# Performance work log

Hardware: AMD Instinct MI355X
Metric: run time of the kernel (lower is better)

Reference implementation:

```python
"""Two layers of a chunk-causal hybrid streaming encoder (Hymba-style parallel head groups),
run for a group of first-chunk requests and a group of later-chunk requests with shared weights.

Layer (pre-RMSNorm, plain residual adds, macaron):
  h = x + 1/2 * SwiGLU_1(RMSNorm(x))
  h = h + W_out [ A(xn) | B(xn) | C(xn) ],  xn = RMSNorm(h), all groups read xn through ONE W_in
  h = h + 1/2 * SwiGLU_2(RMSNorm(h))
final RMSNorm after the last layer.
  A: short gated conv     y = B_g * dwconv3(C_g * h)            (768 ch, 8 groups of 96)
  B: Conformer conv       GLU -> causal dwconv31 (+bias) -> LayerNorm -> swish   (768 ch, 8 groups of 96)
  C: multi-scale pooling  trailing means over 2/4/8/16 frames minus token, per-group linear, per-channel scale
                          (512 ch, 4 groups of 128)
  The final pointwise maps of A and B are the corresponding row blocks of the shared W_out.

Inputs:
  x_prompt      (BATCH, SEQ, D_MODEL)        positions 0..SEQ-1, no history
  x_sample      (DEC_BATCH, DEC_SEQ, D_MODEL) positions PAST_LEN..PAST_LEN+DEC_SEQ-1
  cache_conv_a  (DEPTH, DEC_BATCH, 2, D_A)   last 2 conv inputs (C_g*h) of mixer A
  cache_conv_b  (DEPTH, DEC_BATCH, 30, D_B)  last 30 GLU outputs of mixer B
  cache_pool    (DEPTH, DEC_BATCH, 15, D_C)  last 15 pooling inputs of mixer C
  then the weights.
Outputs (tuple):
  y_prompt (BATCH, SEQ, D_MODEL), y_sample (DEC_BATCH, DEC_SEQ, D_MODEL),
  new_conv_a_prompt (DEPTH, BATCH, 2, D_A), new_conv_b_prompt (DEPTH, BATCH, 30, D_B),
  new_pool_prompt (DEPTH, BATCH, 15, D_C),
  new_conv_a_sample (DEPTH, DEC_BATCH, 2, D_A), new_conv_b_sample (DEPTH, DEC_BATCH, 30, D_B),
  new_pool_sample (DEPTH, DEC_BATCH, 15, D_C)
"""
import jax, jax.numpy as jnp
from jax import lax
import numpy as np

D_MODEL = 2048
BATCH = 2
SEQ = 8192
DEPTH = 2
DEC_BATCH = 8
DEC_SEQ = 64
PAST_LEN = 1024

D_MIX = D_MODEL
D_A = 768
D_B = 768
D_C = 512
K_A = 3
K_B = 31
POOL_WINDOWS = (2, 4, 8, 16)
N_POOL_GROUPS = len(POOL_WINDOWS)
POOL_GROUP = D_C // N_POOL_GROUPS
POOL_PAD = max(POOL_WINDOWS) - 1
D_FF = 5632
D_IN = 3 * D_A + 2 * D_B + D_C
IN_SPLITS = tuple(np.cumsum([D_A, D_A, D_A, D_B, D_B])[:].tolist())
EPS = 1e-6


def _rms(x, g):
    x32 = x.astype(jnp.float32)
    y = x32 * lax.rsqrt(jnp.mean(x32 * x32, axis=-1, keepdims=True) + EPS)
    return (y * g.astype(jnp.float32)).astype(x.dtype)


def _layernorm(x, g, b):
    x32 = x.astype(jnp.float32)
    mu = jnp.mean(x32, axis=-1, keepdims=True)
    xc = x32 - mu
    var = jnp.mean(xc * xc, axis=-1, keepdims=True)
    y = xc * lax.rsqrt(var + EPS) * g.astype(jnp.float32) + b.astype(jnp.float32)
    return y.astype(x.dtype)


def _swiglu(x, wg, wu, wd):
    return (jax.nn.silu(x @ wg) * (x @ wu)) @ wd


def _causal_dwconv(buf, u, w):
    """buf (B, K-1, C) previous inputs, u (B, L, C), w (K, C) -> y (B, L, C), new buf (B, K-1, C)."""
    k, c = w.shape
    full = jnp.concatenate([buf.astype(u.dtype), u], axis=1)
    y = lax.conv_general_dilated(full, w[:, None, :].astype(u.dtype), window_strides=(1,),
                                 padding='VALID', dimension_numbers=('NWC', 'WIO', 'NWC'),
                                 feature_group_count=c)
    return y, full[:, full.shape[1] - (k - 1):]


def _pool_mixer(buf, u, pos0, pool_w, pool_scale):
    """Trailing multi-scale mean (cumulative-sum form) minus token, per-group linear, per-channel scale."""
    bsz, seq_len, _ = u.shape
    full = jnp.concatenate([buf.astype(u.dtype), u], axis=1)
    f32 = full.astype(jnp.float32)
    cs = jnp.concatenate([jnp.zeros((bsz, 1, D_C), jnp.float32), lax.cumsum(f32, axis=1)], axis=1)
    pos = pos0 + jnp.arange(seq_len)
    end = cs[:, POOL_PAD + 1:POOL_PAD + 1 + seq_len]
    means = []
    for g, w in enumerate(POOL_WINDOWS):
        sl = slice(g * POOL_GROUP, (g + 1) * POOL_GROUP)
        s = end[:, :, sl] - cs[:, POOL_PAD + 1 - w:POOL_PAD + 1 - w + seq_len, sl]
        cnt = jnp.minimum(pos + 1, w).astype(jnp.float32)[None, :, None]
        means.append(s / cnt)
    d = (jnp.concatenate(means, axis=-1) - u.astype(jnp.float32)).astype(u.dtype)
    d = d.reshape(bsz, seq_len, N_POOL_GROUPS, POOL_GROUP)
    y = jnp.einsum('blgc,gcd->blgd', d, pool_w).reshape(bsz, seq_len, D_C) * pool_scale
    return y, full[:, full.shape[1] - POOL_PAD:]


def _mixer(xn, buf_a, buf_b, buf_p, pos0, w_in, conv_a_w, conv_b_w, conv_b_bias,
           ln_b_gain, ln_b_bias, pool_w, pool_scale, w_out):
    z = xn @ w_in
    h_a, b_a, c_a, glu_a, glu_g, u_p = jnp.split(z, IN_SPLITS, axis=-1)
    conv_a, nbuf_a = _causal_dwconv(buf_a, c_a * h_a, conv_a_w)
    y_a = b_a * conv_a
    v = glu_a * jax.nn.sigmoid(glu_g)
    conv_b, nbuf_b = _causal_dwconv(buf_b, v, conv_b_w)
    y_b = jax.nn.silu(_layernorm(conv_b + conv_b_bias, ln_b_gain, ln_b_bias))
    y_c, nbuf_p = _pool_mixer(buf_p, u_p, pos0, pool_w, pool_scale)
    out = jnp.concatenate([y_a, y_b, y_c], axis=-1) @ w_out
    return out, nbuf_a, nbuf_b, nbuf_p


def _trunk(x, bufs_a, bufs_b, bufs_p, pos0, ffn1_norm, ffn1_wg, ffn1_wu, ffn1_wd, mix_norm, w_in,
           conv_a_w, conv_b_w, conv_b_bias, ln_b_gain, ln_b_bias, pool_w, pool_scale, w_out,
           ffn2_norm, ffn2_wg, ffn2_wu, ffn2_wd, final_norm):
    h = x
    new_a, new_b, new_p = [], [], []
    for l in range(DEPTH):
        h = h + 0.5 * _swiglu(_rms(h, ffn1_norm[l]), ffn1_wg[l], ffn1_wu[l], ffn1_wd[l])
        m, na, nb, npool = _mixer(_rms(h, mix_norm[l]), bufs_a[l], bufs_b[l], bufs_p[l], pos0,
                                  w_in[l], conv_a_w[l], conv_b_w[l], conv_b_bias[l],
                                  ln_b_gain[l], ln_b_bias[l], pool_w[l], pool_scale[l], w_out[l])
        h = h + m
        h = h + 0.5 * _swiglu(_rms(h, ffn2_norm[l]), ffn2_wg[l], ffn2_wu[l], ffn2_wd[l])
        new_a.append(na)
        new_b.append(nb)
        new_p.append(npool)
    return _rms(h, final_norm), jnp.stack(new_a), jnp.stack(new_b), jnp.stack(new_p)


def setup_inputs(seed: int = 0) -> dict:
    key = jax.random.key(seed)
    ks = jax.random.split(key, 32)
    f = jnp.float32
    nrm = lambda k, shape, s: jax.random.normal(k, shape, f) * s
    return {
        "x_prompt": nrm(ks[0], (BATCH, SEQ, D_MODEL), 1.0),
        "x_sample": nrm(ks[1], (DEC_BATCH, DEC_SEQ, D_MODEL), 1.0),
        "cache_conv_a": nrm(ks[2], (DEPTH, DEC_BATCH, K_A - 1, D_A), 1.0),
        "cache_conv_b": nrm(ks[3], (DEPTH, DEC_BATCH, K_B - 1, D_B), 1.0),
        "cache_pool": nrm(ks[4], (DEPTH, DEC_BATCH, POOL_PAD, D_C), 1.0),
        "ffn1_norm": 1.0 + nrm(ks[5], (DEPTH, D_MODEL), 0.01),
        "ffn1_wg": nrm(ks[6], (DEPTH, D_MODEL, D_FF), D_MODEL ** -0.5),
        "ffn1_wu": nrm(ks[7], (DEPTH, D_MODEL, D_FF), D_MODEL ** -0.5),
        "ffn1_wd": nrm(ks[8], (DEPTH, D_FF, D_MODEL), D_FF ** -0.5),
        "mix_norm": 1.0 + nrm(ks[9], (DEPTH, D_MODEL), 0.01),
        "w_in": nrm(ks[10], (DEPTH, D_MODEL, D_IN), D_MODEL ** -0.5),
        "conv_a_w": nrm(ks[11], (DEPTH, K_A, D_A), K_A ** -0.5),
        "conv_b_w": nrm(ks[12], (DEPTH, K_B, D_B), K_B ** -0.5),
        "conv_b_bias": nrm(ks[13], (DEPTH, D_B), 0.02),
        "ln_b_gain": 1.0 + nrm(ks[14], (DEPTH, D_B), 0.01),
        "ln_b_bias": nrm(ks[15], (DEPTH, D_B), 0.02),
        "pool_w": nrm(ks[16], (DEPTH, N_POOL_GROUPS, POOL_GROUP, POOL_GROUP), POOL_GROUP ** -0.5),
        "pool_scale": 1.0 + nrm(ks[17], (DEPTH, D_C), 0.1),
        "w_out": nrm(ks[18], (DEPTH, D_MIX, D_MODEL), D_MIX ** -0.5),
        "ffn2_norm": 1.0 + nrm(ks[19], (DEPTH, D_MODEL), 0.01),
        "ffn2_wg": nrm(ks[20], (DEPTH, D_MODEL, D_FF), D_MODEL ** -0.5),
        "ffn2_wu": nrm(ks[21], (DEPTH, D_MODEL, D_FF), D_MODEL ** -0.5),
        "ffn2_wd": nrm(ks[22], (DEPTH, D_FF, D_MODEL), D_FF ** -0.5),
        "final_norm": 1.0 + nrm(ks[23], (D_MODEL,), 0.01),
    }


def reference(x_prompt, x_sample, cache_conv_a, cache_conv_b, cache_pool, ffn1_norm, ffn1_wg,
              ffn1_wu, ffn1_wd, mix_norm, w_in, conv_a_w, conv_b_w, conv_b_bias, ln_b_gain,
              ln_b_bias, pool_w, pool_scale, w_out, ffn2_norm, ffn2_wg, ffn2_wu, ffn2_wd, final_norm):
    weights = (ffn1_norm, ffn1_wg, ffn1_wu, ffn1_wd, mix_norm, w_in, conv_a_w, conv_b_w, conv_b_bias,
               ln_b_gain, ln_b_bias, pool_w, pool_scale, w_out, ffn2_norm, ffn2_wg, ffn2_wu, ffn2_wd,
               final_norm)
    bp = x_prompt.shape[0]
    dt = x_prompt.dtype
    zero_a = jnp.zeros((DEPTH, bp, K_A - 1, D_A), dt)
    zero_b = jnp.zeros((DEPTH, bp, K_B - 1, D_B), dt)
    zero_p = jnp.zeros((DEPTH, bp, POOL_PAD, D_C), dt)
    y_prompt, new_a_p, new_b_p, new_pool_p = _trunk(x_prompt, zero_a, zero_b, zero_p, 0, *weights)
    y_sample, new_a_s, new_b_s, new_pool_s = _trunk(x_sample, cache_conv_a, cache_conv_b, cache_pool,
                                                     PAST_LEN, *weights)
    return (y_prompt, y_sample, new_a_p, new_b_p, new_pool_p, new_a_s, new_b_s, new_pool_s)
```

## Files before the change

kernel.hip:

```cpp
#include <hip/hip_runtime.h>
#include <hip/hip_cooperative_groups.h>
#include <cstdio>
#include <cstdint>
namespace cg = cooperative_groups;

#define LAS __attribute__((address_space(3)))
typedef unsigned short bf16_t;
typedef short bf16x8 __attribute__((ext_vector_type(8)));
typedef float f32x4 __attribute__((ext_vector_type(4)));
typedef float f32x2 __attribute__((ext_vector_type(2)));
typedef unsigned u32x4 __attribute__((ext_vector_type(4)));
typedef unsigned u32x2 __attribute__((ext_vector_type(2)));

constexpr int DM = 2048, DFF = 5632, DIN = 4352, DA = 768, DB = 768, DC = 512;
constexpr int MP = 16384, MS = 512, MT = MP + MS;
constexpr float EPS = 1e-6f;
constexpr size_t MiB = 1u << 20;
constexpr size_t WS_SS = 0, WS_W = 1 * MiB, W_LAYER = 157 * MiB;
constexpr size_t W_GU1 = 0, W_D1 = 44 * MiB, W_IN = 66 * MiB, W_OUT = 83 * MiB, W_GU2 = 91 * MiB, W_D2 = 135 * MiB;
constexpr size_t WS_HB = 315 * MiB, WS_ACT = 381 * MiB, WS_CAT = 563 * MiB, WS_SLAB = 629 * MiB, WS_SSP = 645 * MiB, WS_END = 648 * MiB;
constexpr int OFF_A_P = 34603008, OFF_B_P = OFF_A_P + 6144, OFF_P_P = OFF_B_P + 92160, OFF_A_S = OFF_P_P + 30720, OFF_B_S = OFF_A_S + 24576, OFF_P_S = OFF_B_S + 368640;
#ifndef REP_GU
#define REP_GU 1
#endif
// ... 76 lines not shown
struct EpiScaleBf16 {
    static constexpr bool PERM = true, AFTER_DRAIN = false, PREF = true;
    bf16_t* O; int ldc; const float* ss;
    __device__ __forceinline__ void prefetch(const Unit& u, int wr, int fr, float (&sv)[8]) const {
        const int row0 = u.pm * BM + wr * 64 + fr;
#pragma unroll
        for (int ai = 0; ai < 2; ++ai)
#pragma unroll
            for (int m = 0; m < 4; ++m) sv[ai * 4 + m] = ss[row0 + ai * HALF + m * 16];
    }
    __device__ __forceinline__ void operator()(const f32x4 (&acc)[2][2][4][2], const Unit& u, int wr, int wc, int fr, int fq, const float (&sv)[8]) const {
        const int row0 = u.pm * BM + wr * 64 + fr, col0 = u.pn * BM + wc * 32 + 8 * fq;
#pragma unroll
        for (int ai = 0; ai < 2; ++ai)
#pragma unroll
            for (int m = 0; m < 4; ++m) {
                const int row = row0 + ai * HALF + m * 16;
                const float rinv = __builtin_amdgcn_rsqf(sv[ai * 4 + m] * (1.f / DM) + EPS);
                bf16_t* rowp = O + (size_t)row * ldc + col0;
#pragma unroll
                for (int bj = 0; bj < 2; ++bj) { const f32x4 v0 = acc[ai][bj][m][0] * rinv, v1 = acc[ai][bj][m][1] * rinv;
                    u32x4 w; w.x = cvt_pk_bf16(v0[0], v0[1]); w.y = cvt_pk_bf16(v0[2], v0[3]); w.z = cvt_pk_bf16(v1[0], v1[1]); w.w = cvt_pk_bf16(v1[2], v1[3]);
                    *(u32x4*)(rowp + bj * HALF) = w; }
            }
    }
};
struct EpiResid {
    static constexpr bool PERM = true, AFTER_DRAIN = false, PREF = false;
    bf16_t* hb; float* ssn; float scale;
    __device__ __forceinline__ void prefetch(const Unit&, int, int, float (&)[8]) const {}
    __device__ __forceinline__ void operator()(const f32x4 (&acc)[2][2][4][2], const Unit& u, int wr, int wc, int fr, int fq, const float (&)[8]) const {
        const int row0 = u.pm * BM + wr * 64 + fr, col0 = u.pn * BM + wc * 32 + 8 * fq;
        bf16_t* bp0 = hb + (size_t)row0 * DM + col0;
#pragma unroll
        for (int ai = 0; ai < 2; ++ai) {
            u32x4 b[4][2];
#pragma unroll
            for (int m = 0; m < 4; ++m)
#pragma unroll
                for (int bj = 0; bj < 2; ++bj) b[m][bj] = *(const u32x4*)(bp0 + (size_t)(ai * HALF + m * 16) * DM + bj * HALF);
#pragma unroll
            for (int m = 0; m < 4; ++m) {
                const int row = row0 + ai * HALF + m * 16;
                float s = 0.f;
#pragma unroll
                for (int bj = 0; bj < 2; ++bj) { const u32x4 bb = b[m][bj];
                    const f32x4 b0 = (f32x4){bf_lo(bb.x), bf_hi(bb.x), bf_lo(bb.y), bf_hi(bb.y)}, b1 = (f32x4){bf_lo(bb.z), bf_hi(bb.z), bf_lo(bb.w), bf_hi(bb.w)};
                    const f32x4 h0 = b0 + acc[ai][bj][m][0] * scale, h1 = b1 + acc[ai][bj][m][1] * scale;
                    u32x4 w; w.x = cvt_pk_bf16(h0[0], h0[1]); w.y = cvt_pk_bf16(h0[2], h0[3]); w.z = cvt_pk_bf16(h1[0], h1[1]); w.w = cvt_pk_bf16(h1[2], h1[3]);
                    *(u32x4*)(bp0 + (size_t)(ai * HALF + m * 16) * DM + bj * HALF) = w;
                    const f32x4 r0 = (f32x4){bf_lo(w.x), bf_hi(w.x), bf_lo(w.y), bf_hi(w.y)}, r1 = (f32x4){bf_lo(w.z), bf_hi(w.z), bf_lo(w.w), bf_hi(w.w)};
                    s += (r0[0] * r0[0] + r0[1] * r0[1]) + (r0[2] * r0[2] + r0[3] * r0[3]) + (r1[0] * r1[0] + r1[1] * r1[1]) + (r1[2] * r1[2] + r1[3] * r1[3]); }
                s += __shfl_xor(s, 16); s += __shfl_xor(s, 32);
                if (fq == 0) ssn[(size_t)row * 32 + u.pn * 4 + wc] = s;
            }
            asm volatile("" ::: "memory");
        }
    }
};

struct SplitOrder {
    int c, kslice;
    __device__ __forceinline__ bool next(int i, Unit& u) const {
        if (i != 0 || c >= 64) return false;
        u.pm = 64 + (c & 1); u.pn = (c >> 1) & 7; u.kb = (c >> 4) * kslice; return true;
    }
    __device__ __forceinline__ void a_ready(const Unit&) const {}
    __device__ __forceinline__ void done(const Unit&) const {}
};
struct EpiSlab {
    static constexpr bool PERM = true, AFTER_DRAIN = false;
    static constexpr bool PREF = false;
    float* slab; float scale; int kslice;
    __device__ __forceinline__ void prefetch(const Unit&, int, int, float (&)[8]) const {}
    __device__ __forceinline__ void operator()(const f32x4 (&acc)[2][2][4][2], const Unit& u, int wr, int wc, int fr, int fq, const float (&)[8]) const {
        const int row0 = (u.pm - 64) * BM + wr * 64 + fr, col0 = u.pn * BM + wc * 32 + 8 * fq;
        float* sp = slab + (size_t)(u.kb / kslice) * (MS * DM);
#pragma unroll
        for (int ai = 0; ai < 2; ++ai)
#pragma unroll
            for (int m = 0; m < 4; ++m) { float* rp = sp + (size_t)(row0 + ai * HALF + m * 16) * DM + col0;
#pragma unroll
                for (int bj = 0; bj < 2; ++bj)
#pragma unroll
                    for (int n = 0; n < 2; ++n) *(f32x4*)(rp + bj * HALF + n * 4) = acc[ai][bj][m][n] * scale; }
    }
};

template <class Epi, class Sched, bool ALIGN_EPI = false, bool SP2 = false>
// ... 7 lines not shown
        voffA[i] = (unsigned)(R * K + C) * 2u; voffB[i] = (unsigned)(Rb * K + C) * 2u; }
    const size_t kstep = (size_t)(BK * 2);
    const size_t hstep = (size_t)HALF * K * 2;
    const size_t tstep = 2 * hstep;
    const unsigned ldsw = (unsigned)wid * 1024u;
    const int aoff = lds_byte(wr * 64 + fr, fq * 8), boff = lds_byte(wc * 32 + fr, fq * 8);
#define PG8_SA(b, h) (((b) * 2 + (h)) * HTB)
#define PG8_SB(b, h) ((4 + (b) * 2 + (h)) * HTB)
#define PG8_STAGE(bufoff, gbase, voff) do { _Pragma("unroll") for (int _i = 0; _i < 2; ++_i) \
        __builtin_amdgcn_global_load_lds((const unsigned*)((const char*)(gbase) + (voff)[_i]), (LAS unsigned*)(lds + (bufoff) + ldsw + _i * 8192), 16, 0, 0); } while (0)
#define PG8_LDA(dst, b, h) do { _Pragma("unroll") for (int m = 0; m < 4; ++m) _Pragma("unroll") for (int k = 0; k < 2; ++k) dst[m][k] = *(const LAS bf16x8*)(lds + PG8_SA(b, h) + aoff + m * 2048 + k * 1024); } while (0)
#define PG8_LDB(dst, b, h) do { _Pragma("unroll") for (int n = 0; n < 2; ++n) _Pragma("unroll") for (int k = 0; k < 2; ++k) dst[n][k] = *(const LAS bf16x8*)(lds + PG8_SB(b, h) + boff + n * 2048 + k * 1024); } while (0)
#define PG8_MMA(ai, bj, At, Bt) do { __builtin_amdgcn_s_setprio(1); _Pragma("unroll") for (int m = 0; m < 4; ++m) _Pragma("unroll") for (int n = 0; n < 2; ++n) _Pragma("unroll") for (int k = 0; k < 2; ++k) \
        acc[ai][bj][m][n] = __builtin_amdgcn_mfma_f32_16x16x32_bf16(Bt[n][k], At[m][k], acc[ai][bj][m][n], 0, 0, 0); __builtin_amdgcn_s_setprio(0); } while (0)
#define PG8_WAIT_V(n) asm volatile("s_waitcnt vmcnt(" #n ")" ::: "memory")
#define PG8_WAIT_L(n) asm volatile("s_waitcnt lgkmcnt(" #n ")" ::: "memory")
#define PG8_BAR __builtin_amdgcn_s_barrier()
#define PG8_SCHED __builtin_amdgcn_sched_barrier(0)
    Unit cur, nxt; int ui = 0;
    if (!S.next(0, cur)) return;
    f32x4 acc[2][2][4][2];
#pragma unroll
    for (int a = 0; a < 2; ++a)
#pragma unroll
        for (int b = 0; b < 2; ++b)
#pragma unroll
            for (int m = 0; m < 4; ++m)
#pragma unroll
                for (int n = 0; n < 2; ++n) acc[a][b][m][n] = (f32x4){0.f, 0.f, 0.f, 0.f};
    bf16x8 At[4][2], B0[2][2], B1[2][2];
    const char* cA = (const char*)g.A + (size_t)cur.pm * tstep + cur.kb; const char* cB = (const char*)g.Bt + (size_t)cur.pn * tstep + cur.kb;
    S.a_ready(cur);
    float sv[8];
    if constexpr (Epi::PREF) E.prefetch(cur, wr, fr, sv);
    if constexpr (SP2) {
        PG8_STAGE(PG8_SB(0, 0), cB, voffB); PG8_STAGE(PG8_SB(0, 1), cB + hstep, voffB); PG8_STAGE(PG8_SA(0, 0), cA, voffA); PG8_STAGE(PG8_SA(0, 1), cA + hstep, voffA);
        if (wr == 1) PG8_BAR;
        PG8_WAIT_V(2); PG8_BAR;
        PG8_STAGE(PG8_SB(1, 0), cB + kstep, voffB); PG8_STAGE(PG8_SA(1, 0), cA + kstep, voffA); PG8_STAGE(PG8_SB(1, 1), cB + hstep + kstep, voffB);
        PG8_WAIT_V(6); PG8_BAR;
    } else {
        PG8_STAGE(PG8_SB(0, 0), cB, voffB); PG8_STAGE(PG8_SA(0, 0), cA, voffA); PG8_STAGE(PG8_SB(0, 1), cB + hstep, voffB); PG8_STAGE(PG8_SA(0, 1), cA + hstep, voffA);
        if (wr == 1) PG8_BAR;
        PG8_WAIT_V(4); PG8_BAR;
        PG8_STAGE(PG8_SB(1, 0), cB + kstep, voffB); PG8_STAGE(PG8_SA(1, 0), cA + kstep, voffA); PG8_STAGE(PG8_SB(1, 1), cB + hstep + kstep, voffB);
        PG8_WAIT_V(6); PG8_BAR;
    }
    for (;;) {
        const bool has_next = S.next(ui + 1, nxt);
        const char* nA = has_next ? (const char*)g.A + (size_t)nxt.pm * tstep + nxt.kb : cA; const char* nB = has_next ? (const char*)g.Bt + (size_t)nxt.pn * tstep + nxt.kb : cB;
        for (int t = 0; t < nt; t += 2) {
            const bool last = (t == nt - 2);
            const char* a1 = cA + (size_t)(t + 1) * kstep;
            const char* a2 = last ? nA : cA + (size_t)(t + 2) * kstep; const char* b2 = last ? nB : cB + (size_t)(t + 2) * kstep;
            const char* a3 = a2 + kstep; const char* b3 = b2 + kstep;
            if (last && has_next) S.a_ready(nxt);
            if constexpr (SP2) {
            PG8_LDB(B0, 0, 0); PG8_LDB(B1, 0, 1); PG8_SCHED; PG8_LDA(At, 0, 0); PG8_STAGE(PG8_SA(1, 1), a1 + hstep, voffA);
            PG8_WAIT_V(8); PG8_WAIT_L(0); PG8_BAR; PG8_MMA(0, 0, At, B0); PG8_MMA(0, 1, At, B1); PG8_BAR; PG8_SCHED;
            PG8_LDA(At, 0, 1); PG8_STAGE(PG8_SB(0, 0), b2, voffB); PG8_STAGE(PG8_SB(0, 1), b2 + hstep, voffB); PG8_STAGE(PG8_SA(0, 0), a2, voffA);
            PG8_WAIT_V(8); PG8_WAIT_L(0); PG8_BAR; PG8_MMA(1, 0, At, B0); PG8_MMA(1, 1, At, B1); PG8_BAR; PG8_SCHED;
            PG8_LDB(B0, 1, 0); PG8_LDB(B1, 1, 1); PG8_SCHED; PG8_LDA(At, 1, 0); PG8_STAGE(PG8_SA(0, 1), a2 + hstep, voffA);
            PG8_WAIT_V(8); PG8_WAIT_L(0); PG8_BAR; PG8_MMA(0, 0, At, B0); PG8_MMA(0, 1, At, B1); PG8_BAR; PG8_SCHED;
            PG8_LDA(At, 1, 1); PG8_STAGE(PG8_SB(1, 0), b3, voffB); PG8_STAGE(PG8_SB(1, 1), b3 + hstep, voffB); PG8_STAGE(PG8_SA(1, 0), a3, voffA);
            PG8_WAIT_V(8); PG8_WAIT_L(0); PG8_BAR; PG8_MMA(1, 0, At, B0); PG8_MMA(1, 1, At, B1); PG8_BAR; PG8_SCHED;
            } else {
            PG8_LDB(B0, 0, 0); PG8_SCHED; PG8_LDA(At, 0, 0); PG8_STAGE(PG8_SA(1, 1), a1 + hstep, voffA);
            PG8_WAIT_L(8); PG8_BAR; PG8_WAIT_L(0); PG8_MMA(0, 0, At, B0); PG8_BAR; PG8_SCHED;
            PG8_LDB(B1, 0, 1); PG8_STAGE(PG8_SB(0, 0), b2, voffB);
            PG8_BAR; PG8_WAIT_L(0); PG8_MMA(0, 1, At, B1); PG8_BAR;
            PG8_LDA(At, 0, 1); PG8_STAGE(PG8_SA(0, 0), a2, voffA);
            PG8_BAR; PG8_WAIT_L(0); PG8_MMA(1, 0, At, B0); PG8_BAR; PG8_SCHED;
            PG8_STAGE(PG8_SB(0, 1), b2 + hstep, voffB);
            PG8_WAIT_V(6); PG8_BAR; PG8_MMA(1, 1, At, B1); PG8_BAR;
            PG8_LDB(B0, 1, 0); PG8_SCHED; PG8_LDA(At, 1, 0); PG8_STAGE(PG8_SA(0, 1), a2 + hstep, voffA);
            PG8_WAIT_L(8); PG8_BAR; PG8_WAIT_L(0); PG8_MMA(0, 0, At, B0); PG8_BAR; PG8_SCHED;
            PG8_LDB(B1, 1, 1); PG8_STAGE(PG8_SB(1, 0), b3, voffB);
            PG8_BAR; PG8_WAIT_L(0); PG8_MMA(0, 1, At, B1); PG8_BAR;
            PG8_LDA(At, 1, 1); PG8_STAGE(PG8_SA(1, 0), a3, voffA);
            PG8_BAR; PG8_WAIT_L(0); PG8_MMA(1, 0, At, B0); PG8_BAR; PG8_SCHED;
            PG8_STAGE(PG8_SB(1, 1), b3 + hstep, voffB);
            PG8_WAIT_V(6); PG8_BAR; PG8_MMA(1, 1, At, B1); PG8_BAR;
            }
        }
        if constexpr (ALIGN_EPI) { if (wr == 0) PG8_BAR; }
        if constexpr (!Epi::AFTER_DRAIN) { E(acc, cur, wr, wc, fr, fq, sv); S.done(cur); }
        if (!has_next) break;
#pragma unroll
        for (int a = 0; a < 2; ++a)
#pragma unroll
            for (int b = 0; b < 2; ++b)
#pragma unroll
                for (int m = 0; m < 4; ++m)
#pragma unroll
                    for (int n = 0; n < 2; ++n) acc[a][b][m][n] = (f32x4){0.f, 0.f, 0.f, 0.f};
        cur = nxt; cA = nA; cB = nB; ++ui;
        if constexpr (Epi::PREF) E.prefetch(cur, wr, fr, sv);
        if constexpr (ALIGN_EPI) { if (wr == 1) PG8_BAR; }
    }
    PG8_WAIT_V(0);
    if constexpr (!ALIGN_EPI) { if (wr == 0) PG8_BAR; }
    PG8_BAR;
#undef PG8_SA
#undef PG8_SB
#undef PG8_STAGE
#undef PG8_LDA
#undef PG8_LDB
#undef PG8_MMA
#undef PG8_WAIT_V
#undef PG8_WAIT_L
#undef PG8_BAR
#undef PG8_SCHED
}
}

struct Params { const float* in[24]; float* out; unsigned char* ws; };
enum { I_XP = 0, I_XS, I_CA, I_CB, I_CP, I_N1, I_WG1, I_WU1, I_WD1, I_NM, I_WIN, I_CAW, I_CBW, I_CBB, I_LNG, I_LNB, I_PW, I_PS, I_WOUT, I_N2, I_WG2, I_WU2, I_WD2, I_NF };

__device__ __forceinline__ void tr_item(const float* W, int N, const float* gk, bf16_t* WT, int ldk, int drow0, int k0, int n0, LAS float* scr, int lane) {
    const int l16 = lane & 15, kq = lane >> 4;
    f32x4 v[16];
#pragma unroll
    for (int i = 0; i < 16; ++i) v[i] = *(const f32x4*)(W + (size_t)(k0 + 4 * i + kq) * N + n0 + 4 * l16);
    if (gk) {
#pragma unroll
        for (int i = 0; i < 16; ++i) v[i] = v[i] * gk[k0 + 4 * i + kq]; }
#pragma unroll
    for (int i = 0; i < 16; ++i) { LAS float* d = scr + (4 * i + kq) * 65 + 4 * l16; d[0] = v[i][0]; d[1] = v[i][1]; d[2] = v[i][2]; d[3] = v[i][3]; }
    LDS_WAIT(); asm volatile("" ::: "memory");
    const int c = lane & 7;
#pragma unroll
    for (int j = 0; j < 8; ++j) { const int n = (lane >> 3) + 8 * j; const LAS float* s = scr + (8 * c) * 65 + n;
        u32x4 o; o.x = cvt_pk_bf16(s[0 * 65], s[1 * 65]); o.y = cvt_pk_bf16(s[2 * 65], s[3 * 65]); o.z = cvt_pk_bf16(s[4 * 65], s[5 * 65]); o.w = cvt_pk_bf16(s[6 * 65], s[7 * 65]);
        *(u32x4*)(WT + (size_t)(drow0 + n) * ldk + k0 + 8 * c) = o; }
    LDS_WAIT(); asm volatile("" ::: "memory");
}

__device__ __forceinline__ void prologue(const Params& p, LAS unsigned char* lds, int G) {
    const int tid = threadIdx.x, lane = tid & 63, wave = __builtin_amdgcn_readfirstlane(tid >> 6);
    const int gw = blockIdx.x * 8 + wave, NGW = G * 8;
    float* ss = (float*)(p.ws + WS_SS);
    for (int i = blockIdx.x * 512 + tid; i < 6 * MT; i += G * 512) ss[MT + i] = 0.f;
    for (int b = blockIdx.x; b < 256; b += G) {
        const int layer = b >> 7, g = (b >> 5) & 3, n0 = (b & 31) * 64;
        LAS float* Bs = (LAS float*)lds;
        LAS float* As = (LAS float*)(lds + 32768);
        const float* wo = p.in[I_WOUT] + (size_t)layer * DM * DM + (size_t)(1536 + g * 128) * DM + n0;
        const float* ps = p.in[I_PS] + layer * DC + g * 128;
        const float* pw = p.in[I_PW] + (size_t)(layer * 4 + g) * 128 * 128;
#pragma unroll
        for (int i = 0; i < 4; ++i) { const int e = (i * 512 + tid) * 4, d = e >> 6, n = e & 63; const f32x4 v = *(const f32x4*)(wo + (size_t)d * DM + n) * ps[d]; *(LAS f32x4*)(Bs + d * 64 + n) = v; }
#pragma unroll
        for (int i = 0; i < 8; ++i) { const int e = (i * 512 + tid) * 4, c = e >> 7, d = e & 127; const f32x4 v = *(const f32x4*)(pw + e); LAS float* dp = As + c * 129 + d; dp[0] = v[0]; dp[1] = v[1]; dp[2] = v[2]; dp[3] = v[3]; }
        __syncthreads();
        float a[16];
#pragma unroll
        for (int i = 0; i < 16; ++i) a[i] = 0.f;
        for (int d = 0; d < 128; ++d) { const float bv = Bs[d * 64 + lane];
#pragma unroll
            for (int i = 0; i < 16; ++i) a[i] += As[(wave * 16 + i) * 129 + d] * bv; }
        bf16_t* dst = (bf16_t*)(p.ws + WS_W + (size_t)layer * W_LAYER + W_OUT) + (size_t)(n0 + lane) * DM + 1536 + g * 128 + wave * 16;
        u32x4 o0, o1;
        o0.x = cvt_pk_bf16(a[0], a[1]); o0.y = cvt_pk_bf16(a[2], a[3]); o0.z = cvt_pk_bf16(a[4], a[5]); o0.w = cvt_pk_bf16(a[6], a[7]);
        o1.x = cvt_pk_bf16(a[8], a[9]); o1.y = cvt_pk_bf16(a[10], a[11]); o1.z = cvt_pk_bf16(a[12], a[13]); o1.w = cvt_pk_bf16(a[14], a[15]);
        *(u32x4*)dst = o0; *(u32x4*)(dst + 8) = o1;
        __syncthreads();
    }
    LAS float* scr = (LAS float*)(lds + wave * 16640);
    constexpr int PER_LAYER = 2816 * 6 + 2176 + 768;
#pragma unroll 1
    for (int it = gw; it < 2 * PER_LAYER; it += NGW) {
        const int layer = it >= PER_LAYER ? 1 : 0; int r = it - layer * PER_LAYER;
        unsigned char* wl = p.ws + WS_W + (size_t)layer * W_LAYER;
        const float* W; const float* gk = nullptr; bf16_t* WT; int N, ldk, nnb, kind = 0;
        if (r < 2816) { W = p.in[I_WG1] + (size_t)layer * DM * DFF; gk = p.in[I_N1] + layer * DM; WT = (bf16_t*)(wl + W_GU1); N = DFF; ldk = DM; nnb = 88; kind = 1; }
// ... 33 lines not shown
__device__ __forceinline__ void st8_f32(float* p, const float (&v)[8]) {
    *(f32x4*)p = (f32x4){v[0], v[1], v[2], v[3]}; *(f32x4*)(p + 4) = (f32x4){v[4], v[5], v[6], v[7]};
}
__device__ __forceinline__ void st8_bf16(bf16_t* p, const float (&v)[8]) {
    u32x4 w; w.x = cvt_pk_bf16(v[0], v[1]); w.y = cvt_pk_bf16(v[2], v[3]); w.z = cvt_pk_bf16(v[4], v[5]); w.w = cvt_pk_bf16(v[6], v[7]);
    *(u32x4*)p = w;
}

constexpr int TOK = 16, HALO = 30, VROWS = TOK + HALO, CH = 384;
__device__ __forceinline__ void mixer_mid(const Params& p, LAS unsigned char* lds, int G, int layer) {
    int tid = threadIdx.x; asm volatile("" : "+v"(tid));
    const int lane = tid & 63, wave = __builtin_amdgcn_readfirstlane(tid >> 6);
    LAS float* vt = (LAS float*)lds;
    LAS float* cb = (LAS float*)(lds + VROWS * CH * 4);
    const bf16_t* z = (const bf16_t*)(p.ws + WS_ACT);
    bf16_t* cat = (bf16_t*)(p.ws + WS_CAT);
    const float* caw = p.in[I_CAW] + layer * 3 * DA;
    const float* cbw = p.in[I_CBW] + layer * 31 * DB;
    const float* cbb = p.in[I_CBB] + layer * DB;
    const float* lng = p.in[I_LNG] + layer * DB;
    const float* lnb = p.in[I_LNB] + layer * DB;
    for (int ch = blockIdx.x; ch < MT / TOK; ch += G) {
        const bool samp = ch >= MP / TOK;
        int seq, l0, L;
        if (!samp) { seq = ch >> 9; l0 = (ch & 511) * TOK; L = 8192; } else { const int cs = ch - MP / TOK; seq = cs >> 2; l0 = (cs & 3) * TOK; L = 64; }
        const int row0 = ch * TOK;
        const bool lastc = (l0 + TOK == L), fast = (l0 >= 32);
        const float* hist_a = p.in[I_CA] + (size_t)(layer * 8 + seq) * 2 * DA;
        const float* hist_b = p.in[I_CB] + (size_t)(layer * 8 + seq) * 30 * DB;
        const float* hist_p = p.in[I_CP] + (size_t)(layer * 8 + seq) * 15 * DC;
        float* out_a = p.out + (samp ? OFF_A_S + (layer * 8 + seq) * 2 * DA : OFF_A_P + (layer * 2 + seq) * 2 * DA);
        float* out_b = p.out + (samp ? OFF_B_S + (layer * 8 + seq) * 30 * DB : OFF_B_P + (layer * 2 + seq) * 30 * DB);
        float* out_p = p.out + (samp ? OFF_P_S + (layer * 8 + seq) * 15 * DC : OFF_P_P + (layer * 2 + seq) * 15 * DC);
#pragma unroll 1
        for (int hc = 0; hc < 2; ++hc) {
            if (fast) {
                u32x4 ra[5], rg[5];
#pragma unroll
                for (int i = 0; i < 5; ++i) { const int it = tid + 512 * i; if (it < VROWS * (CH / 8)) { const int j = it / (CH / 8), cl = (it - j * (CH / 8)) * 8;
                    const bf16_t* zr = z + (size_t)(row0 - HALO + j) * DIN + hc * CH + cl; ra[i] = *(const u32x4*)(zr + 2304); rg[i] = *(const u32x4*)(zr + 3072); } }
#pragma unroll
                for (int i = 0; i < 5; ++i) { const int it = tid + 512 * i; if (it < VROWS * (CH / 8)) { const int j = it / (CH / 8), cl = (it - j * (CH / 8)) * 8, c8 = hc * CH + cl;
                    float v[8];
                    v[0] = bf_lo(ra[i].x) * sigmoidf_(bf_lo(rg[i].x)); v[1] = bf_hi(ra[i].x) * sigmoidf_(bf_hi(rg[i].x));
                    v[2] = bf_lo(ra[i].y) * sigmoidf_(bf_lo(rg[i].y)); v[3] = bf_hi(ra[i].y) * sigmoidf_(bf_hi(rg[i].y));
                    v[4] = bf_lo(ra[i].z) * sigmoidf_(bf_lo(rg[i].z)); v[5] = bf_hi(ra[i].z) * sigmoidf_(bf_hi(rg[i].z));
                    v[6] = bf_lo(ra[i].w) * sigmoidf_(bf_lo(rg[i].w)); v[7] = bf_hi(ra[i].w) * sigmoidf_(bf_hi(rg[i].w));
                    *(LAS f32x4*)(vt + j * CH + cl) = (f32x4){v[0], v[1], v[2], v[3]}; *(LAS f32x4*)(vt + j * CH + cl + 4) = (f32x4){v[4], v[5], v[6], v[7]};
                    if (lastc && j >= TOK) st8_f32(out_b + (size_t)(j - TOK) * DB + c8, v); } }
            } else
#pragma unroll 1
            for (int it = tid; it < VROWS * (CH / 8); it += 512) {
                const int j = it / (CH / 8), cl = (it - j * (CH / 8)) * 8, c8 = hc * CH + cl, l = l0 - HALO + j;
                float v[8];
                if (l >= 0) { const bf16_t* zr = z + (size_t)(row0 - HALO + j) * DIN; float a[8], g[8]; ld8_bf16(zr + 2304 + c8, a); ld8_bf16(zr + 3072 + c8, g);
#pragma unroll
                    for (int i = 0; i < 8; ++i) v[i] = a[i] * sigmoidf_(g[i]); }
                else if (samp) ld8_f32(hist_b + (size_t)(30 + l) * DB + c8, v);
                else {
#pragma unroll
                    for (int i = 0; i < 8; ++i) v[i] = 0.f; }
                *(LAS f32x4*)(vt + j * CH + cl) = (f32x4){v[0], v[1], v[2], v[3]}; *(LAS f32x4*)(vt + j * CH + cl + 4) = (f32x4){v[4], v[5], v[6], v[7]};
                if (lastc && j >= TOK) st8_f32(out_b + (size_t)(j - TOK) * DB + c8, v);
            }
            __syncthreads();
            if (tid < CH) {
                const int c = hc * CH + tid;
                float wv[31];
#pragma unroll
                for (int k = 0; k < 31; ++k) wv[k] = cbw[k * DB + c];
                const float bias = cbb[c];
                float o[TOK];
#pragma unroll
                for (int i = 0; i < TOK; ++i) o[i] = bias;
                const LAS float* vp = vt + tid;
#pragma unroll
                for (int jj = 0; jj < VROWS; ++jj) { const float x = vp[jj * CH];
#pragma unroll
                    for (int i = 0; i < TOK; ++i) { if (jj - i >= 0 && jj - i <= 30) o[i] += wv[(jj - i >= 0 && jj - i <= 30) ? jj - i : 0] * x; } }
#pragma unroll
                for (int i = 0; i < TOK; ++i) cb[i * DB + c] = o[i];
            }
            __syncthreads();
        }
#pragma unroll 1
        for (int tt = 0; tt < 2; ++tt) { const int tk = wave * 2 + tt; f32x2 x[6]; float s = 0.f;
#pragma unroll
            for (int i = 0; i < 6; ++i) { x[i] = *(const LAS f32x2*)(cb + tk * DB + 128 * i + 2 * lane); s += x[i].x + x[i].y; }
            const float mean = wave_sum(s) * (1.f / DB); float q2 = 0.f;
#pragma unroll
            for (int i = 0; i < 6; ++i) { x[i].x -= mean; x[i].y -= mean; q2 += x[i].x * x[i].x + x[i].y * x[i].y; }
            const float rstd = __builtin_amdgcn_rsqf(wave_sum(q2) * (1.f / DB) + EPS);
#pragma unroll
            for (int i = 0; i < 6; ++i) { const int c = 128 * i + 2 * lane; const f32x2 gg = *(const f32x2*)(lng + c), bb = *(const f32x2*)(lnb + c);
                const float y0 = siluf_(x[i].x * rstd * gg.x + bb.x), y1 = siluf_(x[i].y * rstd * gg.y + bb.y);
                *(unsigned*)(cat + (size_t)(row0 + tk) * DM + DA + c) = cvt_pk_bf16(y0, y1); } }
        if (fast) {
#pragma unroll
            for (int i = 0; i < 3; ++i) { const int it = tid + 512 * i, tk = it / 96, c8 = (it - tk * 96) * 8; const size_t row = row0 + tk; const bf16_t* zr = z + row * DIN + c8;
                u32x4 qa[3], qc[3], qb;
#pragma unroll
                for (int q = 0; q < 3; ++q) { qa[q] = *(const u32x4*)(zr - (2 - q) * DIN); qc[q] = *(const u32x4*)(zr - (2 - q) * DIN + 1536); }
                qb = *(const u32x4*)(zr + 768);
                float y[8], t[8], w[8];
#pragma unroll
                for (int e = 0; e < 8; ++e) y[e] = 0.f;
#pragma unroll
                for (int q = 0; q < 3; ++q) { ld8_f32(caw + q * DA + c8, w);
                    t[0] = bf_lo(qa[q].x) * bf_lo(qc[q].x); t[1] = bf_hi(qa[q].x) * bf_hi(qc[q].x); t[2] = bf_lo(qa[q].y) * bf_lo(qc[q].y); t[3] = bf_hi(qa[q].y) * bf_hi(qc[q].y);
                    t[4] = bf_lo(qa[q].z) * bf_lo(qc[q].z); t[5] = bf_hi(qa[q].z) * bf_hi(qc[q].z); t[6] = bf_lo(qa[q].w) * bf_lo(qc[q].w); t[7] = bf_hi(qa[q].w) * bf_hi(qc[q].w);
#pragma unroll
                    for (int e = 0; e < 8; ++e) y[e] += w[e] * t[e]; }
                y[0] *= bf_lo(qb.x); y[1] *= bf_hi(qb.x); y[2] *= bf_lo(qb.y); y[3] *= bf_hi(qb.y); y[4] *= bf_lo(qb.z); y[5] *= bf_hi(qb.z); y[6] *= bf_lo(qb.w); y[7] *= bf_hi(qb.w);
                st8_bf16(cat + row * DM + c8, y);
                if (lastc && tk >= TOK - 2) st8_f32(out_a + (size_t)(tk - (TOK - 2)) * DA + c8, t); }
#pragma unroll 1
            for (int i = 0; i < 2; ++i) { const int it = tid + 512 * i, tk = it >> 6, c8 = (it & 63) * 8; const size_t row = row0 + tk; const int w = 2 << (c8 >> 7);
                const bf16_t* zr = z + row * DIN + 3840 + c8;
                u32x4 r[16];
#pragma unroll
                for (int q = 0; q < 16; ++q) { r[q] = (u32x4){0u, 0u, 0u, 0u}; if (q < w) r[q] = *(const u32x4*)(zr - (size_t)q * DIN); }
                float sm[8], u0[8];
                u0[0] = bf_lo(r[0].x); u0[1] = bf_hi(r[0].x); u0[2] = bf_lo(r[0].y); u0[3] = bf_hi(r[0].y); u0[4] = bf_lo(r[0].z); u0[5] = bf_hi(r[0].z); u0[6] = bf_lo(r[0].w); u0[7] = bf_hi(r[0].w);
#pragma unroll
                for (int e = 0; e < 8; ++e) sm[e] = u0[e];
#pragma unroll
                for (int q = 1; q < 16; ++q) { sm[0] += bf_lo(r[q].x); sm[1] += bf_hi(r[q].x); sm[2] += bf_lo(r[q].y); sm[3] += bf_hi(r[q].y); sm[4] += bf_lo(r[q].z); sm[5] += bf_hi(r[q].z); sm[6] += bf_lo(r[q].w); sm[7] += bf_hi(r[q].w); }
                const float rc = 1.f / (float)w; float d[8];
#pragma unroll
                for (int e = 0; e < 8; ++e) d[e] = sm[e] * rc - u0[e];
                st8_bf16(cat + row * DM + 1536 + c8, d);
// ... 65 lines not shown
            u32x4 w; w.x = cvt_pk_bf16(v0[0], v0[1]); w.y = cvt_pk_bf16(v0[2], v0[3]); w.z = cvt_pk_bf16(v1[0], v1[1]); w.w = cvt_pk_bf16(v1[2], v1[3]);
            *(u32x4*)(hr + c) = w;
            const float r[8] = {bf_lo(w.x), bf_hi(w.x), bf_lo(w.y), bf_hi(w.y), bf_lo(w.z), bf_hi(w.z), bf_lo(w.w), bf_hi(w.w)};
#pragma unroll
            for (int e = 0; e < 8; ++e) s += r[e] * r[e]; }
        s = wave_sum(s);
        if (lane == 0) ss_out[MP + m] = s;
    }
    const float* ssp = (const float*)(p.ws + WS_SSP);
    for (int r2 = blockIdx.x * 8 + wave; r2 < MP / 2; r2 += G * 8) {
        const int row = r2 * 2 + (lane >> 5);
        float v = ssp[(size_t)row * 32 + (lane & 31)];
#pragma unroll
        for (int o = 1; o < 32; o <<= 1) v += __shfl_xor(v, o);
        if ((lane & 31) == 0) ss_out[row] = v;
    }
}

__device__ __forceinline__ void final_norm(const Params& p, int G) {
    int tid = threadIdx.x; asm volatile("" : "+v"(tid));
    const int lane = tid & 63, wave = __builtin_amdgcn_readfirstlane(tid >> 6);
    const int gw = blockIdx.x * 8 + wave, NGW = G * 8;
    const float* ss = (const float*)(p.ws + WS_SS) + 6 * MT;
    const float* gn = p.in[I_NF];
    const bf16_t* hb = (const bf16_t*)(p.ws + WS_HB);
    for (int m = gw; m < MT; m += NGW) {
        const float rinv = __builtin_amdgcn_rsqf(ss[m] * (1.f / DM) + EPS);
        float* orow = p.out + (size_t)m * DM;
#pragma unroll
        for (int j = 0; j < 4; ++j) { const int c = j * 512 + lane * 8; float b[8], g[8]; ld8_bf16(hb + (size_t)m * DM + c, b); ld8_f32(gn + c, g);
#pragma unroll
            for (int e = 0; e < 8; ++e) b[e] = b[e] * rinv * g[e];
            st8_f32(orow + c, b); }
    }
}

#define XB_TMO      128
#define XB_XCNT(j)  (256  + 64 * (j))
#define XB_XSUB(j)  (1280 + 64 * (j))
#define XB_XGEN(j)  (2304 + 64 * (j))
#define XB_TOP      3328
#define XB_TOPGEN   3392
#define XCD_BAR_WORDS 3456
#define XB_SPIN_CAP (1u << 22)
__device__ __forceinline__ unsigned xb_ld(unsigned* p)              { return __hip_atomic_load(p, __ATOMIC_RELAXED, __HIP_MEMORY_SCOPE_AGENT); }
__device__ __forceinline__ unsigned xb_add(unsigned* p, unsigned v) { return __hip_atomic_fetch_add(p, v, __ATOMIC_RELAXED, __HIP_MEMORY_SCOPE_AGENT); }
__device__ __forceinline__ unsigned xb_xcc_id() { return (unsigned)__builtin_amdgcn_s_getreg((3 << 11) | 20) & 0xFu; }
#define XB_SPIN(cond, bar) do { unsigned _sp = 0; while (cond) { __builtin_amdgcn_s_sleep(1); \
    if ((++_sp & 255u) == 0u) { if (xb_ld(&(bar)[XB_TMO])) break; if (_sp > XB_SPIN_CAP) { atomicAdd(&(bar)[XB_TMO], 1u); break; } } } } while (0)
struct XcdBarrier { unsigned* bar; unsigned x; volatile LAS unsigned* st; };
__device__ __forceinline__ XcdBarrier xcd_barrier_post(unsigned* bar, volatile LAS unsigned* st) {
    XcdBarrier b; b.bar = bar; b.x = xb_xcc_id(); b.st = st;
    if (threadIdx.x == 0) (void)xb_add(&bar[XB_XCNT(b.x)], 1u);
    return b;
}
__device__ __forceinline__ void xcd_barrier_complete(unsigned* bar, unsigned x, unsigned& nloc, unsigned& nx) {
    const unsigned G = gridDim.x * gridDim.y * gridDim.z;
    unsigned sum, cnt, mine, sp = 0u;
    for (;;) {
        sum = 0u; cnt = 0u; mine = 0u;
#pragma unroll
        for (unsigned j = 0; j < 16; ++j) { const unsigned c = xb_ld(&bar[XB_XCNT(j)]); sum += c; cnt += (c > 0u) ? 1u : 0u; mine = (j == x) ? c : mine; }
        if (sum == G) break;
        __builtin_amdgcn_s_sleep(1);
        if ((++sp & 255u) == 0u) { if (xb_ld(&bar[XB_TMO])) break; if (sp > XB_SPIN_CAP) { atomicAdd(&bar[XB_TMO], 1u); break; } }
    }
// ... 41 lines not shown
    volatile LAS unsigned* misc = (volatile LAS unsigned*)(lds + MISC_OFF);
    if (threadIdx.x < 2) misc[threadIdx.x] = 0u;
    __syncthreads();
    const XcdBarrier xbar = xcd_barrier_post((unsigned*)(p.ws + WS_BAR), misc);
#pragma unroll 1
    for (int rep = 0; rep < REP_PRO; ++rep)
    prologue(p, lds, G);
    grid.sync();
#define GRID_BAR() xcd_barrier(xbar)

    for (int st = 0; st < 6; ++st) {
        const int layer = st / 3, sub = st - layer * 3;
        unsigned char* wl = p.ws + WS_W + (size_t)layer * W_LAYER;
        if (sub != 1) {
            const int f = sub >> 1;
            const float* ss_in = ssb + (size_t)(layer * 3 + (f ? 2 : 0)) * MT;
            float* ss_out = ssb + (size_t)(layer * 3 + (f ? 3 : 1)) * MT;
            const bf16_t* wgu = (const bf16_t*)(wl + (f ? W_GU2 : W_GU1));
            const bf16_t* wd = (const bf16_t*)(wl + (f ? W_D2 : W_D1));
            { pg8::Gemm g{hb, wgu, MT, 2 * DFF, DM, DM / 64}; pg8::StaticOrder S; S.init(MT, 2 * DFF, G, (int)blockIdx.x);
              pg8::EpiSwiGLU E{act, ss_in};
#pragma unroll 1
              for (int rep = 0; rep < REP_GU; ++rep)
              pg8::gemm_phase<pg8::EpiSwiGLU, pg8::StaticOrder, true, true>(lds, g, S, E); }
            GRID_BAR();
            { const bool first = (st == 0);
              { pg8::Gemm g{act, wd, MP, DM, DFF, DFF / 64}; pg8::StaticOrder S; S.init(MP, DM, G, (int)blockIdx.x);
                pg8::EpiResid E{hb, (float*)(p.ws + WS_SSP), 0.5f};
                pg8::gemm_phase<pg8::EpiResid, pg8::StaticOrder, true, true>(lds, g, S, E); }
              { pg8::Gemm g{act, wd, MT, DM, DFF, DFF / 256}; pg8::SplitOrder S{(int)blockIdx.x, (DFF / 4) * 2};
                pg8::EpiSlab E{(float*)(p.ws + WS_SLAB), 0.5f, (DFF / 4) * 2};
                pg8::gemm_phase<pg8::EpiSlab, pg8::SplitOrder, true, true>(lds, g, S, E); } }
            GRID_BAR();
            sample_fixup(p, G, ss_out);
            GRID_BAR();
        } else {
            const float* ss_in = ssb + (size_t)(layer * 3 + 1) * MT;
            float* ss_out = ssb + (size_t)(layer * 3 + 2) * MT;
            { pg8::Gemm g{hb, (const bf16_t*)(wl + W_IN), MT, DIN, DM, DM / 64}; pg8::StaticOrder S; S.init(MT, DIN, G, (int)blockIdx.x);
              pg8::EpiScaleBf16 E{act, DIN, ss_in};
#pragma unroll 1
              for (int rep = 0; rep < REP_WIN; ++rep)
              pg8::gemm_phase<pg8::EpiScaleBf16, pg8::StaticOrder, true, true>(lds, g, S, E); }
            GRID_BAR();
#pragma unroll 1
            for (int rep = 0; rep < REP_MIX; ++rep)
            mixer_mid(p, lds, G, layer);
            GRID_BAR();
            { pg8::Gemm g{cat, (const bf16_t*)(wl + W_OUT), MP, DM, DM, DM / 64}; pg8::StaticOrder S; S.init(MP, DM, G, (int)blockIdx.x);
              pg8::EpiResid E{hb, (float*)(p.ws + WS_SSP), 1.0f};
              pg8::gemm_phase<pg8::EpiResid, pg8::StaticOrder, true, true>(lds, g, S, E); }
            { pg8::Gemm g{cat, (const bf16_t*)(wl + W_OUT), MT, DM, DM, DM / 256}; pg8::SplitOrder S{(int)blockIdx.x, (DM / 4) * 2};
              pg8::EpiSlab E{(float*)(p.ws + WS_SLAB), 1.0f, (DM / 4) * 2};
              pg8::gemm_phase<pg8::EpiSlab, pg8::SplitOrder, true, true>(lds, g, S, E); }
            GRID_BAR();
            sample_fixup(p, G, ss_out);
            GRID_BAR();
        }
    }
    final_norm(p, G);
}

extern "C" void kernel_launch(void* const* d_in, const int* in_sizes, int n_in, void* d_out, int out_size, void* d_ws, size_t ws_size, hipStream_t stream) {
    static int grid = 0;
    if (grid == 0) {
        if (n_in != 24 || ws_size < WS_END) { fprintf(stderr, "kernel_launch: need 24 inputs and >= %zu bytes of workspace (got %d, %zu)\n", (size_t)WS_END, n_in, ws_size); grid = -1; return; }
        int dev = 0, cus = 0, per_cu = 0;
        hipGetDevice(&dev);
        hipDeviceGetAttribute(&cus, hipDeviceAttributeMultiprocessorCount, dev);
        hipFuncSetAttribute((const void*)fwd_megakernel, hipFuncAttributeMaxDynamicSharedMemorySize, LDS_BYTES);
        hipOccupancyMaxActiveBlocksPerMultiprocessor(&per_cu, (const void*)fwd_megakernel, 512, LDS_BYTES);
        if (per_cu < 1) { fprintf(stderr, "kernel_launch: occupancy query returned %d\n", per_cu); per_cu = 1; }
        grid = cus * per_cu;
    }
    if (grid < 0) return;
    if (hipMemsetAsync((char*)d_ws + WS_BAR, 0, WS_BAR_BYTES, stream) != hipSuccess) { fprintf(stderr, "kernel_launch: memset failed\n"); return; }
    Params p{};
    for (int i = 0; i < 24; ++i) p.in[i] = (const float*)d_in[i];
    p.out = (float*)d_out; p.ws = (unsigned char*)d_ws;
    void* args[] = {&p};
    hipError_t e = hipLaunchCooperativeKernel((void*)fwd_megakernel, dim3(grid), dim3(512), args, LDS_BYTES, stream);
    if (e != hipSuccess) fprintf(stderr, "cooperative launch failed: %s (grid %d)\n", hipGetErrorString(e), grid);
}
```

Before: 5.470 ms.

## Prefetch epilogue operands, hoist mixer loads, fuse final fixup into final norm

EpiResid now loads all residual tiles up front, and the GEMM loop stages per-row sum-of-squares into LDS through async global_load_lds, double-buffered across units. The mixer prefetches the second channel chunk's GLU inputs while the first is processed, and one inner loop is no longer unrolled. The last sample_fixup pass and its grid barrier are folded into a new final_fused routine that reduces the split-K slabs and applies the final RMSNorm in one pass. The ss-buffer zeroing loop is removed. The changes save barriers and hide latency but raise register pressure and depend on LDS buffer slots staying free.

```diff
diff --git a/kernel.hip b/kernel.hip
--- a/kernel.hip
+++ b/kernel.hip
@@ -132,19 +132,21 @@
     __device__ __forceinline__ void operator()(const f32x4 (&acc)[2][2][4][2], const Unit& u, int wr, int wc, int fr, int fq, const float (&)[8]) const {
         const int row0 = u.pm * BM + wr * 64 + fr, col0 = u.pn * BM + wc * 32 + 8 * fq;
         bf16_t* bp0 = hb + (size_t)row0 * DM + col0;
+        u32x4 b[2][4][2];
+#pragma unroll
+        for (int ai = 0; ai < 2; ++ai)
+#pragma unroll
+            for (int m = 0; m < 4; ++m)
+#pragma unroll
+                for (int bj = 0; bj < 2; ++bj) b[ai][m][bj] = *(const u32x4*)(bp0 + (size_t)(ai * HALF + m * 16) * DM + bj * HALF);
 #pragma unroll
         for (int ai = 0; ai < 2; ++ai) {
-            u32x4 b[4][2];
-#pragma unroll
-            for (int m = 0; m < 4; ++m)
-#pragma unroll
-                for (int bj = 0; bj < 2; ++bj) b[m][bj] = *(const u32x4*)(bp0 + (size_t)(ai * HALF + m * 16) * DM + bj * HALF);
 #pragma unroll
             for (int m = 0; m < 4; ++m) {
                 const int row = row0 + ai * HALF + m * 16;
                 float s = 0.f;
 #pragma unroll
-                for (int bj = 0; bj < 2; ++bj) { const u32x4 bb = b[m][bj];
+                for (int bj = 0; bj < 2; ++bj) { const u32x4 bb = b[ai][m][bj];
                     const f32x4 b0 = (f32x4){bf_lo(bb.x), bf_hi(bb.x), bf_lo(bb.y), bf_hi(bb.y)}, b1 = (f32x4){bf_lo(bb.z), bf_hi(bb.z), bf_lo(bb.w), bf_hi(bb.w)};
                     const f32x4 h0 = b0 + acc[ai][bj][m][0] * scale, h1 = b1 + acc[ai][bj][m][1] * scale;
                     u32x4 w; w.x = cvt_pk_bf16(h0[0], h0[1]); w.y = cvt_pk_bf16(h0[2], h0[3]); w.z = cvt_pk_bf16(h1[0], h1[1]); w.w = cvt_pk_bf16(h1[2], h1[3]);
@@ -154,7 +156,6 @@
                 s += __shfl_xor(s, 16); s += __shfl_xor(s, 32);
                 if (fq == 0) ssn[(size_t)row * 32 + u.pn * 4 + wc] = s;
             }
-            asm volatile("" ::: "memory");
         }
     }
 };
@@ -228,7 +229,8 @@
     const char* cA = (const char*)g.A + (size_t)cur.pm * tstep + cur.kb; const char* cB = (const char*)g.Bt + (size_t)cur.pn * tstep + cur.kb;
     S.a_ready(cur);
     float sv[8];
-    if constexpr (Epi::PREF) E.prefetch(cur, wr, fr, sv);
+#define PG8_SS_DMA(u, buf) do { if constexpr (Epi::PREF) { if (wid == 0) __builtin_amdgcn_global_load_lds((const unsigned*)(E.ss + (size_t)(u).pm * BM + 4 * lane), (LAS unsigned*)(lds + STAGE_BYTES + (buf) * 1024), 16, 0, 0); } } while (0)
+    PG8_SS_DMA(cur, 0);
     if constexpr (SP2) {
         PG8_STAGE(PG8_SB(0, 0), cB, voffB); PG8_STAGE(PG8_SB(0, 1), cB + hstep, voffB); PG8_STAGE(PG8_SA(0, 0), cA, voffA); PG8_STAGE(PG8_SA(0, 1), cA + hstep, voffA);
         if (wr == 1) PG8_BAR;
@@ -280,6 +282,12 @@
             }
         }
         if constexpr (ALIGN_EPI) { if (wr == 0) PG8_BAR; }
+        if constexpr (Epi::PREF) {
+#pragma unroll
+            for (int ai = 0; ai < 2; ++ai)
+#pragma unroll
+                for (int m = 0; m < 4; ++m) sv[ai * 4 + m] = *(const LAS float*)(lds + STAGE_BYTES + (ui & 1) * 1024 + 4 * (ai * HALF + wr * 64 + m * 16 + fr));
+        }
         if constexpr (!Epi::AFTER_DRAIN) { E(acc, cur, wr, wc, fr, fq, sv); S.done(cur); }
         if (!has_next) break;
 #pragma unroll
@@ -291,12 +299,13 @@
 #pragma unroll
                     for (int n = 0; n < 2; ++n) acc[a][b][m][n] = (f32x4){0.f, 0.f, 0.f, 0.f};
         cur = nxt; cA = nA; cB = nB; ++ui;
-        if constexpr (Epi::PREF) E.prefetch(cur, wr, fr, sv);
+        PG8_SS_DMA(cur, ui & 1);
         if constexpr (ALIGN_EPI) { if (wr == 1) PG8_BAR; }
     }
     PG8_WAIT_V(0);
     if constexpr (!ALIGN_EPI) { if (wr == 0) PG8_BAR; }
     PG8_BAR;
+#undef PG8_SS_DMA
 #undef PG8_SA
 #undef PG8_SB
 #undef PG8_STAGE
@@ -336,7 +345,6 @@
     const int tid = threadIdx.x, lane = tid & 63, wave = __builtin_amdgcn_readfirstlane(tid >> 6);
     const int gw = blockIdx.x * 8 + wave, NGW = G * 8;
     float* ss = (float*)(p.ws + WS_SS);
-    for (int i = blockIdx.x * 512 + tid; i < 6 * MT; i += G * 512) ss[MT + i] = 0.f;
     for (int b = blockIdx.x; b < 256; b += G) {
         const int layer = b >> 7, g = (b >> 5) & 3, n0 = (b & 31) * 64;
         LAS float* Bs = (LAS float*)lds;
@@ -436,13 +444,13 @@
         float* out_a = p.out + (samp ? OFF_A_S + (layer * 8 + seq) * 2 * DA : OFF_A_P + (layer * 2 + seq) * 2 * DA);
         float* out_b = p.out + (samp ? OFF_B_S + (layer * 8 + seq) * 30 * DB : OFF_B_P + (layer * 2 + seq) * 30 * DB);
         float* out_p = p.out + (samp ? OFF_P_S + (layer * 8 + seq) * 15 * DC : OFF_P_P + (layer * 2 + seq) * 15 * DC);
+        u32x4 ra[5], rg[5];
+#define MIX_VLOAD(hc_) do { _Pragma("unroll") for (int i = 0; i < 5; ++i) { const int it = tid + 512 * i; if (it < VROWS * (CH / 8)) { const int j = it / (CH / 8), cl = (it - j * (CH / 8)) * 8; \
+            const bf16_t* zr = z + (size_t)(row0 - HALO + j) * DIN + (hc_) * CH + cl; ra[i] = *(const u32x4*)(zr + 2304); rg[i] = *(const u32x4*)(zr + 3072); } } } while (0)
+        if (fast) MIX_VLOAD(0);
 #pragma unroll 1
         for (int hc = 0; hc < 2; ++hc) {
             if (fast) {
-                u32x4 ra[5], rg[5];
-#pragma unroll
-                for (int i = 0; i < 5; ++i) { const int it = tid + 512 * i; if (it < VROWS * (CH / 8)) { const int j = it / (CH / 8), cl = (it - j * (CH / 8)) * 8;
-                    const bf16_t* zr = z + (size_t)(row0 - HALO + j) * DIN + hc * CH + cl; ra[i] = *(const u32x4*)(zr + 2304); rg[i] = *(const u32x4*)(zr + 3072); } }
 #pragma unroll
                 for (int i = 0; i < 5; ++i) { const int it = tid + 512 * i; if (it < VROWS * (CH / 8)) { const int j = it / (CH / 8), cl = (it - j * (CH / 8)) * 8, c8 = hc * CH + cl;
                     float v[8];
@@ -452,6 +460,7 @@
                     v[6] = bf_lo(ra[i].w) * sigmoidf_(bf_lo(rg[i].w)); v[7] = bf_hi(ra[i].w) * sigmoidf_(bf_hi(rg[i].w));
                     *(LAS f32x4*)(vt + j * CH + cl) = (f32x4){v[0], v[1], v[2], v[3]}; *(LAS f32x4*)(vt + j * CH + cl + 4) = (f32x4){v[4], v[5], v[6], v[7]};
                     if (lastc && j >= TOK) st8_f32(out_b + (size_t)(j - TOK) * DB + c8, v); } }
+                if (hc == 0) MIX_VLOAD(1);
             } else
 #pragma unroll 1
             for (int it = tid; it < VROWS * (CH / 8); it += 512) {
@@ -500,7 +509,7 @@
                 const float y0 = siluf_(x[i].x * rstd * gg.x + bb.x), y1 = siluf_(x[i].y * rstd * gg.y + bb.y);
                 *(unsigned*)(cat + (size_t)(row0 + tk) * DM + DA + c) = cvt_pk_bf16(y0, y1); } }
         if (fast) {
-#pragma unroll
+#pragma unroll 1
             for (int i = 0; i < 3; ++i) { const int it = tid + 512 * i, tk = it / 96, c8 = (it - tk * 96) * 8; const size_t row = row0 + tk; const bf16_t* zr = z + row * DIN + c8;
                 u32x4 qa[3], qc[3], qb;
 #pragma unroll
@@ -632,6 +641,45 @@
 #pragma unroll
             for (int e = 0; e < 8; ++e) b[e] = b[e] * rinv * g[e];
             st8_f32(orow + c, b); }
+    }
+}
+
+__device__ __forceinline__ void final_fused(const Params& p, int G) {
+    int tid = threadIdx.x; asm volatile("" : "+v"(tid));
+    const int lane = tid & 63, wave = __builtin_amdgcn_readfirstlane(tid >> 6);
+    const int gw = blockIdx.x * 8 + wave, NGW = G * 8;
+    const float* gn = p.in[I_NF];
+    const bf16_t* hb = (const bf16_t*)(p.ws + WS_HB);
+    const float* ssp = (const float*)(p.ws + WS_SSP);
+    const float* slab = (const float*)(p.ws + WS_SLAB);
+    for (int m = gw; m < MT; m += NGW) {
+        float b[4][8]; float s;
+#pragma unroll
+        for (int j = 0; j < 4; ++j) ld8_bf16(hb + (size_t)m * DM + j * 512 + lane * 8, b[j]);
+        if (m < MP) {
+            float v = ssp[(size_t)m * 32 + (lane & 31)];
+#pragma unroll
+            for (int o = 1; o < 32; o <<= 1) v += __shfl_xor(v, o);
+            s = v;
+        } else {
+            s = 0.f;
+#pragma unroll
+            for (int j = 0; j < 4; ++j) {
+#pragma unroll
+                for (int q = 0; q < 4; ++q) { float t[8]; ld8_f32(slab + (size_t)q * (MS * DM) + (size_t)(m - MP) * DM + j * 512 + lane * 8, t);
+#pragma unroll
+                    for (int e = 0; e < 8; ++e) b[j][e] += t[e]; }
+#pragma unroll
+                for (int e = 0; e < 8; ++e) s += b[j][e] * b[j][e]; }
+            s = wave_sum(s);
+        }
+        const float rinv = __builtin_amdgcn_rsqf(s * (1.f / DM) + EPS);
+        float* orow = p.out + (size_t)m * DM;
+#pragma unroll
+        for (int j = 0; j < 4; ++j) { const int c = j * 512 + lane * 8; float g[8]; ld8_f32(gn + c, g);
+#pragma unroll
+            for (int e = 0; e < 8; ++e) b[j][e] = b[j][e] * rinv * g[e];
+            st8_f32(orow + c, b[j]); }
     }
 }
 
@@ -739,8 +787,7 @@
                 pg8::EpiSlab E{(float*)(p.ws + WS_SLAB), 0.5f, (DFF / 4) * 2};
                 pg8::gemm_phase<pg8::EpiSlab, pg8::SplitOrder, true, true>(lds, g, S, E); } }
             GRID_BAR();
-            sample_fixup(p, G, ss_out);
-            GRID_BAR();
+            if (st != 5) { sample_fixup(p, G, ss_out); GRID_BAR(); }
         } else {
             const float* ss_in = ssb + (size_t)(layer * 3 + 1) * MT;
             float* ss_out = ssb + (size_t)(layer * 3 + 2) * MT;
@@ -765,7 +812,7 @@
             GRID_BAR();
         }
     }
-    final_norm(p, G);
+    final_fused(p, G);
 }
 
 extern "C" void kernel_launch(void* const* d_in, const int* in_sizes, int n_in, void* d_out, int out_size, void* d_ws, size_t ws_size, hipStream_t stream) {
```

Result: no change. 5.447 ms, median of 2 (-0.4%).
